# Performance work log

Hardware: AMD Instinct MI355X
Metric: run time of the kernel (lower is better)

Reference implementation:

```python
import math
import jax
import jax.numpy as jnp
from jax import lax

D_MODEL = 1024
BATCH = 32
SEQ = 2048
DEPTH = 4

GRID_W = 64
CTX_LEN = 256
N_MIXERS = 4
EPS = 1e-6
ROPE_THETA = 10000.0
Q_BLOCK = 128
NEG_INF = -1e30

MLA_HEADS = 16
MLA_NOPE = 64
MLA_ROPE = 32
MLA_QK = MLA_NOPE + MLA_ROPE
MLA_V = 64
MLA_Q_LORA = 384
MLA_KV_LORA = 256

S5_GROUP = 16
S5_GROUPS = D_MODEL // S5_GROUP
S5_STATE = 64
S5_DT_MIN = 1e-3
S5_DT_MAX = 1e-1

NA_HEADS = 16
NA_HEAD_DIM = D_MODEL // NA_HEADS
NA_WIN_H = 8
NA_WIN_W = 16

GQA_HEADS = 8
GQA_KV_HEADS = 2
GQA_HEAD_DIM = D_MODEL // GQA_HEADS

FFN_HIDDEN = -(-(8 * D_MODEL) // (3 * 256)) * 256


def rmsnorm(x, g):
    xf = x.astype(jnp.float32)
    y = xf * lax.rsqrt(jnp.mean(xf * xf, axis=-1, keepdims=True) + EPS)
    return (y * g.astype(jnp.float32)).astype(x.dtype)


def modulate(x, g, shift, scale):
    return rmsnorm(x, g) * (1 + scale) + shift


def ada_terms(cvec, w, b):
    m = jax.nn.silu(cvec) @ w + b
    return jnp.split(m[..., None, :], 6, axis=-1)


def swiglu(h, w_in, w_out):
    a, b = jnp.split(h @ w_in, 2, axis=-1)
    return (jax.nn.silu(a) * b) @ w_out


def axial_rope_tables(n_tokens, rot_dim):
    t = jnp.arange(n_tokens, dtype=jnp.int32)
    axis_dim = rot_dim // 2
    inv_freq = ROPE_THETA ** (-jnp.arange(0, axis_dim, 2, dtype=jnp.float32) / axis_dim)

    def table(pos):
        ang = pos.astype(jnp.float32)[:, None] * inv_freq[None, :]
        return jnp.cos(ang), jnp.sin(ang)

    return table(t // GRID_W), table(t % GRID_W)


def rotate_pairs(x, cos, sin):
    d2 = x.shape[-1] // 2
    x1, x2 = x[..., :d2], x[..., d2:]
    c, s = cos[:, None, :], sin[:, None, :]
    return jnp.concatenate([x1 * c - x2 * s, x1 * s + x2 * c], axis=-1).astype(x.dtype)


def apply_axial_rope(x, tables):
    (cos_r, sin_r), (cos_c, sin_c) = tables
    half = x.shape[-1] // 2
    return jnp.concatenate([rotate_pairs(x[..., :half], cos_r, sin_r),
                            rotate_pairs(x[..., half:], cos_c, sin_c)], axis=-1)


def ctx_attention(q, k, v):
    B, C, H, dk = q.shape
    Hk = k.shape[2]
    qg = q.reshape(B, C, Hk, H // Hk, dk)
    s = jnp.einsum('bqkgd,bnkd->bkgqn', qg, k).astype(jnp.float32) * (dk ** -0.5)
    p = jax.nn.softmax(s, axis=-1).astype(v.dtype)
    o = jnp.einsum('bkgqn,bnkd->bqkgd', p, v)
    return o.reshape(B, C, H, v.shape[-1])


def latent_attention(q, kc, vc, kl, vl):
    B, S, H, dk = q.shape
    Hk = kl.shape[2]
    G = H // Hk
    dv = vl.shape[-1]
    k = jnp.concatenate([kc, kl], axis=1)
    v = jnp.concatenate([vc, vl], axis=1)
    nb = S // Q_BLOCK
    qb = q.reshape(B, nb, Q_BLOCK, Hk, G, dk).transpose(1, 0, 2, 3, 4, 5)
    scale = dk ** -0.5

    def one_block(qi):
        s = jnp.einsum('bqkgd,bnkd->bkgqn', qi, k).astype(jnp.float32) * scale
        p = jax.nn.softmax(s, axis=-1).astype(v.dtype)
        return jnp.einsum('bkgqn,bnkd->bqkgd', p, v)

    o = lax.map(one_block, qb)
    return o.transpose(1, 0, 2, 3, 4, 5).reshape(B, S, H, dv)


def qk_normed_qkv(h, w_qkv, n_q, n_kv, dh, g_qn, g_kn, tables, need_q):
    B, L, _ = h.shape
    q_cols = n_q * dh
    if need_q:
        z = h @ w_qkv
        q = rmsnorm(z[..., :q_cols].reshape(B, L, n_q, dh), g_qn)
        kv = z[..., q_cols:]
    else:
        q = None
        kv = h @ w_qkv[:, q_cols:]
    k = rmsnorm(kv[..., :n_kv * dh].reshape(B, L, n_kv, dh), g_kn)
    v = kv[..., n_kv * dh:].reshape(B, L, n_kv, dh)
    if tables is not None:
        k = apply_axial_rope(k, tables)
        if need_q:
            q = apply_axial_rope(q, tables)
    return q, k, v


def mla_queries(h, w_in, g_q, w_uq, g_qn, tables):
    B, L, _ = h.shape
    cq = rmsnorm(h @ w_in[:, :MLA_Q_LORA], g_q)
    q = rmsnorm((cq @ w_uq).reshape(B, L, MLA_HEADS, MLA_QK), g_qn)
    if tables is not None:
        q = jnp.concatenate([q[..., :MLA_NOPE], apply_axial_rope(q[..., MLA_NOPE:], tables)], axis=-1)
    return q


def mla_keys_values(h, w_in, g_kv, w_ukv, g_kn, tables):
    B, L, _ = h.shape
    z = h @ w_in[:, MLA_Q_LORA:]
    ckv = rmsnorm(z[..., :MLA_KV_LORA], g_kv)
    k_rope = jnp.broadcast_to(z[..., None, MLA_KV_LORA:], (B, L, MLA_HEADS, MLA_ROPE))
    kv = (ckv @ w_ukv).reshape(B, L, MLA_HEADS, MLA_NOPE + MLA_V)
    k = rmsnorm(jnp.concatenate([kv[..., :MLA_NOPE], k_rope], axis=-1), g_kn)
    if tables is not None:
        k = jnp.concatenate([k[..., :MLA_NOPE], apply_axial_rope(k[..., MLA_NOPE:], tables)], axis=-1)
    return k, kv[..., MLA_NOPE:]


def mla_mixer(hc, hl, w_in, g_q, g_kv, w_uq, w_ukv, g_qn, g_kn, w_o, tables, ctx_out):
    B, S, _ = hl.shape
    kc, vc = mla_keys_values(hc, w_in, g_kv, w_ukv, g_kn, None)
    kl, vl = mla_keys_values(hl, w_in, g_kv, w_ukv, g_kn, tables)
    ql = mla_queries(hl, w_in, g_q, w_uq, g_qn, tables)
    yl = latent_attention(ql, kc, vc, kl, vl).reshape(B, S, MLA_HEADS * MLA_V) @ w_o
    yc = None
    if ctx_out:
        qc = mla_queries(hc, w_in, g_q, w_uq, g_qn, None)
        yc = ctx_attention(qc, kc, vc).reshape(B, hc.shape[1], MLA_HEADS * MLA_V) @ w_o
    return yc, yl


def s5_discretise(a_re, a_im, log_dt, b_re, b_im):
    f32 = jnp.float32
    a_re, a_im = a_re.astype(f32), a_im.astype(f32)
    b_re, b_im = b_re.astype(f32), b_im.astype(f32)
    dt = jnp.exp(log_dt.astype(f32))[:, None]
    mag = jnp.exp(dt * a_re)
    ab_re = mag * jnp.cos(dt * a_im)
    ab_im = mag * jnp.sin(dt * a_im)
    den = a_re * a_re + a_im * a_im
    nr = ab_re - 1.0
    f_re = (nr * a_re + ab_im * a_im) / den
    f_im = (ab_im * a_re - nr * a_im) / den
    bb_re = f_re[..., None] * b_re - f_im[..., None] * b_im
    bb_im = f_re[..., None] * b_im + f_im[..., None] * b_re
    return ab_re, ab_im, bb_re, bb_im


def complex_affine_combine(e1, e2):
    a1r, a1i, b1r, b1i = e1
    a2r, a2i, b2r, b2i = e2
    return (a2r * a1r - a2i * a1i, a2r * a1i + a2i * a1r,
            a2r * b1r - a2i * b1i + b2r, a2r * b1i + a2i * b1r + b2i)


def s5_scan(ab_re, ab_im, bu_re, bu_im, reverse):
    L = bu_re.shape[1]
    a_re = jnp.broadcast_to(ab_re, (1, L) + ab_re.shape)
    a_im = jnp.broadcast_to(ab_im, (1, L) + ab_im.shape)
    _, _, h_re, h_im = lax.associative_scan(complex_affine_combine, (a_re, a_im, bu_re, bu_im),
                                            reverse=reverse, axis=1)
    return h_re, h_im


def s5_drive(u, bb_re, bb_im):
    return (jnp.einsum('blgc,gpc->blgp', u, bb_re), jnp.einsum('blgc,gpc->blgp', u, bb_im))


def s5_readout(h_re, h_im, c_re, c_im):
    return jnp.einsum('blgp,gcp->blgc', h_re, c_re) - jnp.einsum('blgp,gcp->blgc', h_im, c_im)


def s5_glu(y, w_glu):
    g = jax.nn.gelu(y)
    a, b = jnp.split(g @ w_glu, 2, axis=-1)
    return a * jax.nn.sigmoid(b)


def s5_mixer(hc, hl, a_re, a_im, log_dt, b_re, b_im, c_re, c_im, d_skip, w_glu, ctx_out):
    f32 = jnp.float32
    B, S, D = hl.shape
    C = hc.shape[1]
    uc = hc.astype(f32).reshape(B, C, S5_GROUPS, S5_GROUP)
    ul = hl.astype(f32).reshape(B, S, S5_GROUPS, S5_GROUP)
    yl = d_skip.astype(f32) * hl.astype(f32)
    yc = d_skip.astype(f32) * hc.astype(f32) if ctx_out else None
    for direction in range(2):
        reverse = direction == 1
        ab_re, ab_im, bb_re, bb_im = s5_discretise(a_re[direction], a_im[direction], log_dt[direction],
                                                   b_re[direction], b_im[direction])
        cr, ci = c_re[direction].astype(f32), c_im[direction].astype(f32)
        bc_re, bc_im = s5_drive(uc, bb_re, bb_im)
        sc_re, sc_im = s5_scan(ab_re, ab_im, bc_re, bc_im, reverse)
        edge_c = 0 if reverse else C - 1
        h0_re, h0_im = sc_re[:, edge_c], sc_im[:, edge_c]
        bl_re, bl_im = s5_drive(ul, bb_re, bb_im)
        edge_l = S - 1 if reverse else 0
        bl_re = bl_re.at[:, edge_l].add(ab_re * h0_re - ab_im * h0_im)
        bl_im = bl_im.at[:, edge_l].add(ab_re * h0_im + ab_im * h0_re)
        sl_re, sl_im = s5_scan(ab_re, ab_im, bl_re, bl_im, reverse)
        yl = yl + s5_readout(sl_re, sl_im, cr, ci).reshape(B, S, D)
        if ctx_out:
            yc = yc + s5_readout(sc_re, sc_im, cr, ci).reshape(B, C, D)
    out_l = s5_glu(yl.astype(hl.dtype), w_glu)
    out_c = s5_glu(yc.astype(hc.dtype), w_glu) if ctx_out else None
    return out_c, out_l


def na_mixer(hc, hl, w_qkv, g_qn, g_kn, rpb, w_o, ctx_out):
    B, S, _ = hl.shape
    rows = S // GRID_W
    kh = min(NA_WIN_H, rows)
    qc, kc, vc = qk_normed_qkv(hc, w_qkv, NA_HEADS, NA_HEADS, NA_HEAD_DIM, g_qn, g_kn, None, ctx_out)
    ql, kl, vl = qk_normed_qkv(hl, w_qkv, NA_HEADS, NA_HEADS, NA_HEAD_DIM, g_qn, g_kn, None, True)
    grid = (B, rows, GRID_W, NA_HEADS, NA_HEAD_DIM)
    q_grid, k_grid, v_grid = ql.reshape(grid), kl.reshape(grid), vl.reshape(grid)
    j = jnp.arange(GRID_W)
    col_start = jnp.clip(j - NA_WIN_W // 2, 0, GRID_W - NA_WIN_W)
    col_ok = (j[None, :] >= col_start[:, None]) & (j[None, :] < col_start[:, None] + NA_WIN_W)
    col_idx = jnp.clip(j[None, :] - j[:, None] + NA_WIN_W - 1, 0, 2 * NA_WIN_W - 2)
    key_ok = jnp.broadcast_to(col_ok[:, None, :], (GRID_W, kh, GRID_W)).reshape(GRID_W, kh * GRID_W)
# ... rest of the reference not shown
```

## Files before the change

### kernel.hip

```cpp
#include <hip/hip_runtime.h>
#include <hip/hip_cooperative_groups.h>
#include <cstdio>
#include <cstring>
namespace cg = cooperative_groups;

#define DI __device__ __forceinline__
#define LAS __attribute__((address_space(3)))
typedef unsigned short bf16_t;
typedef short bf16x8 __attribute__((ext_vector_type(8)));
typedef short s16x4 __attribute__((ext_vector_type(4)));
typedef float f32x4 __attribute__((ext_vector_type(4)));
typedef float f32x16 __attribute__((ext_vector_type(16)));
typedef unsigned u32x4 __attribute__((ext_vector_type(4)));
typedef unsigned u32x2 __attribute__((ext_vector_type(2)));
typedef __bf16 bf2_t __attribute__((ext_vector_type(2)));
typedef float f2_t __attribute__((ext_vector_type(2)));

constexpr int NB = 32, SEQ = 2048, CTXL = 256, TT = 2304, NR = NB * TT, DM = 1024, FH = 2816;
constexpr float EPS = 1e-6f, LOG2E = 1.4426950408889634f, L2_10000 = 13.287712379549449f;
constexpr int LDS_BYTES = 133120 + 64;

enum { I_X, I_C, I_CTX, I_CCTX, I_ADAW, I_ADAB, I_NMIX, I_NFFN, I_FWIN, I_FWOUT,
       I_MWIN, I_MGQ, I_MGKV, I_MWUQ, I_MWUKV, I_MGQN, I_MGKN, I_MWO,
       I_SARE, I_SAIM, I_SLDT, I_SBRE, I_SBIM, I_SCRE, I_SCIM, I_SD, I_SWGLU,
// ... 89 lines not shown
                bf16_t* rowp = O + (size_t)(row0 + ai * HALF + m * 16) * ldc;
#pragma unroll
                for (int bj = 0; bj < 2; ++bj) {
                    const int c = col0 + bj * HALF; const int cc = remap ? (c >> 7) * 160 + (c & 127) : c;
                    const f32x4 v0 = acc[ai][bj][m][0], v1 = acc[ai][bj][m][1];
                    *(u32x4*)(rowp + cc) = (u32x4){pk_bf16(v0[0], v0[1]), pk_bf16(v0[2], v0[3]), pk_bf16(v1[0], v1[1]), pk_bf16(v1[2], v1[3])};
                }
            }
    }
};
struct EpiSwiglu {
    static constexpr bool PERM = true;
    bf16_t* O; int ldc;
    DI void operator()(const f32x4 (&acc)[2][2][4][2], const Unit& u, int wr, int wc, int fr, int fq) const {
        const int row0 = u.pm * BM + wr * 64 + fr, col0 = u.pn * HALF + wc * 32 + 8 * fq;
#pragma unroll
        for (int ai = 0; ai < 2; ++ai)
#pragma unroll
            for (int m = 0; m < 4; ++m) {
                float v[8];
#pragma unroll
                for (int n = 0; n < 2; ++n)
#pragma unroll
                    for (int i = 0; i < 4; ++i) v[n * 4 + i] = silu_f(acc[ai][0][m][n][i]) * acc[ai][1][m][n][i];
                *(u32x4*)(O + (size_t)(row0 + ai * HALF + m * 16) * ldc + col0) = pack8(v);
            }
    }
};
struct EpiGluRes {
    static constexpr bool PERM = true;
    float* lat; float* xc; const float* ada; int gidx;
    DI void operator()(const f32x4 (&acc)[2][2][4][2], const Unit& u, int wr, int wc, int fr, int fq) const {
        float* base = tile_res_base(lat, xc, u.pm);
        const float* gate = ada + (size_t)tile_ada_row(u.pm) * 6144 + gidx * 1024;
        const int col0 = u.pn * HALF + wc * 32 + 8 * fq;
        const f32x4 g0 = *(const f32x4*)(gate + col0), g1 = *(const f32x4*)(gate + col0 + 4);
#pragma unroll
        for (int ai = 0; ai < 2; ++ai)
#pragma unroll
            for (int m = 0; m < 4; ++m) {
                float* rp = base + ((size_t)(ai * HALF + wr * 64 + m * 16 + fr) << 10) + col0;
                f32x4 x0 = *(f32x4*)rp, x1 = *(f32x4*)(rp + 4);
#pragma unroll
                for (int i = 0; i < 4; ++i) {
                    x0[i] += g0[i] * (acc[ai][0][m][0][i] * sigmoid_f(acc[ai][1][m][0][i]));
                    x1[i] += g1[i] * (acc[ai][0][m][1][i] * sigmoid_f(acc[ai][1][m][1][i]));
                }
                *(f32x4*)rp = x0; *(f32x4*)(rp + 4) = x1;
            }
    }
};
struct EpiRes {
    static constexpr bool PERM = false;
    float* lat; float* xc; const float* ada; int gidx;
    DI void operator()(const f32x4 (&acc)[2][2][4][2], const Unit& u, int wr, int wc, int fr, int fq) const {
        float* base = tile_res_base(lat, xc, u.pm);
        const float* gate = ada + (size_t)tile_ada_row(u.pm) * 6144 + gidx * 1024;
        const int col0 = u.pn * BM + wc * 32 + 4 * fq;
        f32x4 gv[2][2];
#pragma unroll
        for (int bj = 0; bj < 2; ++bj)
#pragma unroll
            for (int n = 0; n < 2; ++n) gv[bj][n] = *(const f32x4*)(gate + col0 + bj * HALF + n * 16);
#pragma unroll
        for (int ai = 0; ai < 2; ++ai)
#pragma unroll
            for (int m = 0; m < 4; ++m) {
                float* rp = base + ((size_t)(ai * HALF + wr * 64 + m * 16 + fr) << 10) + col0;
#pragma unroll
                for (int bj = 0; bj < 2; ++bj)
#pragma unroll
                    for (int n = 0; n < 2; ++n) {
                        f32x4 x = *(f32x4*)(rp + bj * HALF + n * 16);
                        x += gv[bj][n] * acc[ai][bj][m][n];
                        *(f32x4*)(rp + bj * HALF + n * 16) = x;
                    }
            }
    }
};

template <class Epi>
DI void gemm_phase(LAS unsigned char* lds, const Gemm g, const Order& S, const Epi& E) {
    const int TIDX = otid(); const int BIDX = obid(); (void)TIDX; (void)BIDX;
    const int tid = TIDX, wid = __builtin_amdgcn_readfirstlane(tid >> 6), lane = tid & 63, wr = wid >> 2, wc = wid & 3, fr = lane & 15, fq = lane >> 4;
    const int K = g.K, nt = K / BK;
    unsigned voffA[2], voffB[2];
#pragma unroll
    for (int i = 0; i < 2; ++i) { int R, C; stage_rc(tid * 16 + i * 8192, R, C); const int Rb = Epi::PERM ? ((R & ~31) + perm32(R & 31)) : R;
        voffA[i] = (unsigned)(R * g.lda + C) * 2u; voffB[i] = (unsigned)(Rb * K + C) * 2u; }
    const size_t kstep = (size_t)(BK * 2);
    const size_t hstep = (size_t)HALF * K * 2, hstepA = (size_t)HALF * g.lda * 2;
    const size_t tstep = 2 * hstep, tstepA = 2 * hstepA;
    const unsigned ldsw = (unsigned)wid * 1024u;
    const int aoff = lds_byte(wr * 64 + fr, fq * 8), boff = lds_byte(wc * 32 + fr, fq * 8);
#define PG8_SA(b, h) (((b) * 2 + (h)) * HTB)
#define PG8_SB(b, h) ((4 + (b) * 2 + (h)) * HTB)
#define PG8_STAGE(bufoff, gbase, voff) do { _Pragma("unroll") for (int _i = 0; _i < 2; ++_i) \
        __builtin_amdgcn_global_load_lds((const unsigned*)((const char*)(gbase) + (voff)[_i]), (LAS unsigned*)(lds + (bufoff) + ldsw + _i * 8192), 16, 0, 0); } while (0)
#define PG8_LDA(dst, b, h) do { _Pragma("unroll") for (int m = 0; m < 4; ++m) _Pragma("unroll") for (int k = 0; k < 2; ++k) dst[m][k] = *(const LAS bf16x8*)(lds + PG8_SA(b, h) + aoff + m * 2048 + k * 1024); } while (0)
#define PG8_LDB(dst, b, h) do { _Pragma("unroll") for (int n = 0; n < 2; ++n) _Pragma("unroll") for (int k = 0; k < 2; ++k) dst[n][k] = *(const LAS bf16x8*)(lds + PG8_SB(b, h) + boff + n * 2048 + k * 1024); } while (0)
#define PG8_MMA(ai, bj, At, Bt) do { __builtin_amdgcn_s_setprio(1); _Pragma("unroll") for (int m = 0; m < 4; ++m) _Pragma("unroll") for (int n = 0; n < 2; ++n) _Pragma("unroll") for (int k = 0; k < 2; ++k) \
        acc[ai][bj][m][n] = __builtin_amdgcn_mfma_f32_16x16x32_bf16(Bt[n][k], At[m][k], acc[ai][bj][m][n], 0, 0, 0); __builtin_amdgcn_s_setprio(0); } while (0)
#define PG8_WAIT_V(n) asm volatile("s_waitcnt vmcnt(" #n ")" ::: "memory")
#define PG8_WAIT_L(n) asm volatile("s_waitcnt lgkmcnt(" #n ")" ::: "memory")
#define PG8_BAR __builtin_amdgcn_s_barrier()
#define PG8_SCHED __builtin_amdgcn_sched_barrier(0)
    Unit cur, nxt; int ui = 0;
    if (!S.next(0, cur)) return;
    f32x4 acc[2][2][4][2];
#pragma unroll
    for (int a = 0; a < 2; ++a)
#pragma unroll
        for (int b = 0; b < 2; ++b)
#pragma unroll
            for (int m = 0; m < 4; ++m)
#pragma unroll
                for (int n = 0; n < 2; ++n) acc[a][b][m][n] = (f32x4){0.f, 0.f, 0.f, 0.f};
    bf16x8 At[4][2], B0[2][2], B1[2][2];
    const char* cA = (const char*)g.A + (size_t)cur.pm * tstepA; const char* cB = (const char*)g.Bt + (size_t)cur.pn * tstep;
    PG8_STAGE(PG8_SB(0, 0), cB, voffB); PG8_STAGE(PG8_SA(0, 0), cA, voffA); PG8_STAGE(PG8_SB(0, 1), cB + hstep, voffB); PG8_STAGE(PG8_SA(0, 1), cA + hstepA, voffA);
    if (wr == 1) PG8_BAR;
    PG8_WAIT_V(4); PG8_BAR;
    PG8_STAGE(PG8_SB(1, 0), cB + kstep, voffB); PG8_STAGE(PG8_SA(1, 0), cA + kstep, voffA); PG8_STAGE(PG8_SB(1, 1), cB + hstep + kstep, voffB);
    PG8_WAIT_V(6); PG8_BAR;
    for (;;) {
        const bool has_next = S.next(ui + 1, nxt);
// ... 220 lines not shown
DI void mla_r2(bf16_t* QB, bf16_t* KV, const bf16_t* Z, const float* gqn, const float* gkn) {
    const int TIDX = otid(); const int BIDX = obid(); (void)TIDX; (void)BIDX;
    const int wave = TIDX >> 6, lane = TIDX & 63, hd = lane >> 2, sub = lane & 3;
    for (int row = BIDX * 8 + wave; row < NR; row += gridDim.x * 8) {
        const int b = row / TT, t = row - b * TT; const bool latent = t >= CTXL; const int s = t - CTXL;
        const bf16_t* z = Z + (size_t)row * 768;
        bf16_t* qp = QB + (size_t)row * 1536 + hd * 96;
        bf16_t* kp = KV + (size_t)row * 2560 + hd * 160;
        unsigned zq[3];
#pragma unroll
        for (int i = 0; i < 3; ++i) zq[i] = *(const unsigned*)(z + lane * 6 + 2 * i);
        const u32x2 zk = *(const u32x2*)(z + 384 + lane * 4);
        const u32x4 q0 = *(const u32x4*)(qp + sub * 16), q1 = *(const u32x4*)(qp + sub * 16 + 8), q2 = *(const u32x4*)(qp + 64 + sub * 8);
        const u32x4 k0 = *(const u32x4*)(kp + sub * 16), k1 = *(const u32x4*)(kp + sub * 16 + 8);
        const u32x4 v0 = *(const u32x4*)(kp + 64 + sub * 16), v1 = *(const u32x4*)(kp + 64 + sub * 16 + 8);
        const u32x4 k2 = *(const u32x4*)(z + 640 + sub * 8);
        asm volatile("s_waitcnt vmcnt(0)" ::: "memory");
        float sq0 = 0.f, sk0 = 0.f;
#pragma unroll
        for (int i = 0; i < 3; ++i) { const float a0 = bf_lo(zq[i]), a1 = bf_hi(zq[i]); sq0 += a0 * a0 + a1 * a1; }
        { const float a0 = bf_lo(zk[0]), a1 = bf_hi(zk[0]), a2 = bf_lo(zk[1]), a3 = bf_hi(zk[1]); sk0 = a0 * a0 + a1 * a1 + a2 * a2 + a3 * a3; }
        sq0 = wsum(sq0); sk0 = wsum(sk0);
        const float rq0 = rsqrtf(sq0 * (1.f / 384.f) + EPS), rk0 = rsqrtf(sk0 * (1.f / 256.f) + EPS);
        float qn[16], qr[8], kn[16], kr[8], vv[16];
        unpack8(q0, qn); unpack8(q1, qn + 8); unpack8(q2, qr);
        unpack8(k0, kn); unpack8(k1, kn + 8); unpack8(k2, kr);
        unpack8(v0, vv); unpack8(v1, vv + 8);
#pragma unroll
        for (int i = 0; i < 16; ++i) { qn[i] *= rq0; kn[i] *= rk0; vv[i] *= rk0; }
#pragma unroll
        for (int i = 0; i < 8; ++i) qr[i] *= rq0;
        float sq = 0.f, sk = 0.f;
#pragma unroll
        for (int i = 0; i < 16; ++i) { sq += qn[i] * qn[i]; sk += kn[i] * kn[i]; }
#pragma unroll
        for (int i = 0; i < 8; ++i) { sq += qr[i] * qr[i]; sk += kr[i] * kr[i]; }
        sq += __shfl_xor(sq, 1); sq += __shfl_xor(sq, 2);
        sk += __shfl_xor(sk, 1); sk += __shfl_xor(sk, 2);
        const float rq = rsqrtf(sq * (1.f / 96.f) + EPS), rk = rsqrtf(sk * (1.f / 96.f) + EPS);
#pragma unroll
        for (int i = 0; i < 16; ++i) { qn[i] *= rq * gqn[sub * 16 + i]; kn[i] *= rk * gkn[sub * 16 + i]; }
#pragma unroll
        for (int i = 0; i < 8; ++i) { qr[i] *= rq * gqn[64 + sub * 8 + i]; kr[i] *= rk * gkn[64 + sub * 8 + i]; }
        if (latent) { mla_rope8(qr, sub, s); mla_rope8(kr, sub, s); }
        *(u32x4*)(qp + sub * 16) = pack8(qn); *(u32x4*)(qp + sub * 16 + 8) = pack8(qn + 8); *(u32x4*)(qp + 64 + sub * 8) = pack8(qr);
        *(u32x4*)(kp + sub * 16) = pack8(kn); *(u32x4*)(kp + sub * 16 + 8) = pack8(kn + 8); *(u32x4*)(kp + 64 + sub * 8) = pack8(kr);
        *(u32x4*)(kp + 96 + sub * 16) = pack8(vv); *(u32x4*)(kp + 96 + sub * 16 + 8) = pack8(vv + 8);
    }
}

template <int HD, int LPH, int ROPE>
DI void headnorm_phase(bf16_t* X, int stride, int nq, int koff, int nk, const float* gq, const float* gk) {
    const int TIDX = otid(); const int BIDX = obid(); (void)TIDX; (void)BIDX;
    constexpr int HPP = 64 / LPH;
    const int wave = TIDX >> 6, lane = TIDX & 63, sub = lane % LPH, hl = lane / LPH;
    for (int row = BIDX * 8 + wave; row < NR; row += gridDim.x * 8) {
        const int b = row / TT, t = row - b * TT; const bool latent = t >= CTXL; const int s = t - CTXL;
        for (int pass = 0; pass < 2; ++pass) {
            const int nh = pass ? nk : nq, base = pass ? koff : 0; const float* g = pass ? gk : gq;
            for (int h0 = 0; h0 < nh; h0 += HPP) {
                const int hd = h0 + hl; const bool act = hd < nh;
                bf16_t* ptr = X + (size_t)row * stride + base + hd * HD + sub * 16;
                u32x4 u0 = (u32x4){0, 0, 0, 0}, u1 = (u32x4){0, 0, 0, 0};
                if (act) { u0 = *(const u32x4*)ptr; u1 = *(const u32x4*)(ptr + 8); }
                float v[16]; unpack8(u0, v); unpack8(u1, v + 8);
                float ss = 0.f;
#pragma unroll
                for (int i = 0; i < 16; ++i) ss += v[i] * v[i];
#pragma unroll
                for (int o = 1; o < LPH; o <<= 1) ss += __shfl_xor(ss, o);
                const float rr = rsqrtf(ss * (1.f / HD) + EPS);
#pragma unroll
                for (int i = 0; i < 16; ++i) v[i] *= rr * g[sub * 16 + i];
                if (ROPE) {
                    if (latent) {
                        const int axis = sub >> 2; const bool isx2 = (sub >> 1) & 1;
                        const float pos = (float)(axis ? (s & 63) : (s >> 6));
#pragma unroll
                        for (int i = 0; i < 16; ++i) {
                            const float other = __shfl_xor(v[i], 2);
                            const int fi = (sub & 1) * 16 + i;
                            const float ang = pos * fexp2(-(float)fi * (L2_10000 / 32.f));
                            const float c = __cosf(ang), sn = __sinf(ang);
                            v[i] = isx2 ? (other * sn + v[i] * c) : (v[i] * c - other * sn);
                        }
                    }
                }
                if (act) { *(u32x4*)ptr = pack8(v); *(u32x4*)(ptr + 8) = pack8(v + 8); }
            }
        }
    }
}

struct AttnArgs { const bf16_t* Q; const bf16_t* K; const bf16_t* V; bf16_t* O; int qs, qh, ks, kh, vs, vh, nheads, gshift, ctx_out; const float* rpb; float sc; };

template <int DK, int DV, int NA>
DI void attn_phase(LAS unsigned char* lds, const AttnArgs a) {
    const int TIDX = otid(); const int BIDX = obid(); (void)TIDX; (void)BIDX;
    constexpr int KROW = DK * 2 + 16, VROW = DV * 2 + 16;
    constexpr int KBUF = 64 * KROW, VBUF = 64 * VROW;
    constexpr int OFFK = 0, OFFV = 2 * KBUF, OFFR = OFFV + 2 * VBUF;
    constexpr int KCH = DK / 8, VCH = DV / 8, NKC = 64 * KCH, NVC = 64 * VCH;
    constexpr int KPT = (NKC + 511) / 512, VPT = (NVC + 511) / 512;
    constexpr int NK0 = DK / 16, NQG = NK0 / 2;
    const int tid = TIDX, wave = __builtin_amdgcn_readfirstlane(tid >> 6), lane = tid & 63, r = lane & 31, hh = lane >> 5;
    const int i16 = lane & 15, tq = i16 >> 2, tp = i16 & 3, blk = (lane >> 4) & 1;
    const int nlat = NB * a.nheads * 8, ntot = nlat + (a.ctx_out ? NB * a.nheads : 0);
    LAS float* rpbL = (LAS float*)(lds + OFFR);
    for (int item = BIDX; item < ntot; item += gridDim.x) {
        int b, h, qb = 0; const bool isctx = item >= nlat;
        if (!isctx) { const int R = item >> 8, u = item & 255; const int qp = (R * 8 + (u & 7)) * 4 + (u >> 6); qb = (u >> 3) & 7; h = qp % a.nheads; b = qp / a.nheads; }
        else { const int bh = item - nlat; h = bh % a.nheads; b = bh / a.nheads; }
        const int hk = h >> a.gshift;
        const size_t rb = (size_t)b * TT;
        const bf16_t* Kb = a.K + hk * a.kh; const bf16_t* Vb = a.V + hk * a.vh;
        int ntiles = isctx ? 4 : 36, rlo = 0, wi = 0, wr0 = 0, c0 = 0;
        if (NA) {
            if (!isctx) { const int i0 = qb * 4; rlo = clampi(i0 - 4, 0, 24); const int rhi = clampi(i0 - 1, 0, 24) + 8; ntiles = 4 + rhi - rlo;
                wi = i0 + (wave >> 1); wr0 = clampi(wi - 4, 0, 24); c0 = (wave & 1) * 32; }
            if (tid < 465) rpbL[64 + tid] = a.rpb[h * 465 + tid] * LOG2E;
        }
        const size_t qrow = rb + (isctx ? 0 : 256 + qb * 256) + wave * 32 + r;
        bf16x8 qf[DK / 16];
#pragma unroll
        for (int k0 = 0; k0 < DK / 16; ++k0) qf[k0] = *(const bf16x8*)(a.Q + qrow * a.qs + h * a.qh + k0 * 16 + hh * 8);
        u32x4 kreg[KPT], vreg[VPT];
#define ATT_TILE_ROW(j) ((NA && (j) >= 4) ? rb + 256 + (size_t)(rlo + (j) - 4) * 64 : rb + (size_t)(j) * 64)
#define ATT_GLOADK(j) do { const size_t _tr = ATT_TILE_ROW(j); \
        _Pragma("unroll") for (int _i = 0; _i < KPT; ++_i) { const int _c = tid + _i * 512; if (_c < NKC) { const int _row = _c / KCH, _cc = _c - _row * KCH; kreg[_i] = *(const u32x4*)(Kb + (_tr + _row) * a.ks + _cc * 8); } } } while (0)
#define ATT_GLOADV(j) do { const size_t _tr = ATT_TILE_ROW(j); \
        _Pragma("unroll") for (int _i = 0; _i < VPT; ++_i) { const int _c = tid + _i * 512; if (_c < NVC) { const int _row = _c / VCH, _cc = _c - _row * VCH; vreg[_i] = *(const u32x4*)(Vb + (_tr + _row) * a.vs + _cc * 8); } } } while (0)
#define ATT_LSTOREK(buf) do { \
        _Pragma("unroll") for (int _i = 0; _i < KPT; ++_i) { const int _c = tid + _i * 512; if (_c < NKC) { const int _row = _c / KCH, _cc = _c - _row * KCH; *(LAS u32x4*)(lds + OFFK + (buf) * KBUF + _row * KROW + _cc * 16) = kreg[_i]; } } } while (0)
#define ATT_LSTOREV(buf) do { \
        _Pragma("unroll") for (int _i = 0; _i < VPT; ++_i) { const int _c = tid + _i * 512; if (_c < NVC) { const int _row = _c / VCH, _cc = _c - _row * VCH; *(LAS u32x4*)(lds + OFFV + (buf) * VBUF + _row * VROW + _cc * 16) = vreg[_i]; } } } while (0)
#define ATT_KFRAG(buf, idx) (*(const LAS bf16x8*)(lds + OFFK + (buf) * KBUF + (((idx) / NK0) * 32 + r) * KROW + ((idx) % NK0) * 32 + hh * 16))
#define ATT_QK(dst, buf) do { \
        _Pragma("unroll") for (int _x = 0; _x < 2 * NK0; ++_x) { const bf16x8 kf = ATT_KFRAG(buf, _x); \
            dst[_x / NK0] = __builtin_amdgcn_mfma_f32_32x32x16_bf16(kf, qf[_x % NK0], (_x % NK0) == 0 ? zero16 : dst[_x / NK0], 0, 0, 0); } } while (0)
#define ATT_ACTIVE(j) (!(NA && (j) >= 4) || ((rlo + (j) - 4 >= wr0) && (rlo + (j) - 4 < wr0 + 8)))
#define ATT_TILE(j, S, SN) do { \
        if ((j) + 2 < ntiles) ATT_GLOADK((j) + 2); \
        if ((j) + 1 < ntiles) ATT_GLOADV((j) + 1); \
        if (ATT_ACTIVE(j)) { \
            const int nb = ((j) + 1) & 1; \
            const LAS unsigned char* Vt = lds + OFFV + ((j) & 1) * VBUF; \
            bf16x8 kfr[2][NQG]; \
            _Pragma("unroll") for (int q = 0; q < NQG; ++q) kfr[0][q] = ATT_KFRAG(nb, q); \
            float mx = m_run; \
            if (NA && (j) >= 4) { \
                const int kr = rlo + (j) - 4; \
                const int ri = kr - wi + 7, qj = c0 + r, cs = clampi(qj - 8, 0, 48); \
                const LAS float* bp = rpbL + 64 + ri * 31 + (4 * hh - qj + 15); \
                const int vb = 4 * hh - cs; \
                _Pragma("unroll") for (int kb = 0; kb < 2; ++kb) \
                    _Pragma("unroll") for (int i = 0; i < 16; ++i) { \
                        const int ci = kb * 32 + (i & 3) + 8 * (i >> 2); \
                        const bool valid = (unsigned)(vb + ci) < 16u; \
                        const float x = valid ? __builtin_fmaf(S[kb][i], a.sc, bp[ci]) : -1e30f; \
                        S[kb][i] = x; mx = fmaxf(mx, x); } \
                mx = fmaxf(mx, __shfl_xor(mx, 32)); \
            } else { \
                float mr = -1e30f; \
                _Pragma("unroll") for (int kb = 0; kb < 2; ++kb) \
                    _Pragma("unroll") for (int i = 0; i < 16; ++i) mr = fmaxf(mr, S[kb][i]); \
                mr = fmaxf(mr, __shfl_xor(mr, 32)); \
                mx = fmaxf(mx, mr * a.sc); \
            } \
            if (__any(mx != m_run)) { \
                const float alpha = fexp2(m_run - mx); \
                lsum *= alpha; \
                _Pragma("unroll") for (int d = 0; d < DV / 32; ++d) \
                    _Pragma("unroll") for (int i = 0; i < 16; ++i) o[d][i] *= alpha; \
            } \
            m_run = mx; \
            __builtin_amdgcn_sched_barrier(0); \
            _Pragma("unroll") for (int grp = 0; grp < 4; ++grp) { \
                const int kb = grp >> 1, st = grp & 1; \
                if (grp < 3) { _Pragma("unroll") for (int q = 0; q < NQG; ++q) kfr[(grp + 1) & 1][q] = ATT_KFRAG(nb, (grp + 1) * NQG + q); } \
                bf16x8 vf[DV / 32]; \
                _Pragma("unroll") for (int d = 0; d < DV / 32; ++d) { \
                    const LAS unsigned char* ad = Vt + (kb * 32 + 16 * st + 4 * hh + tq) * VROW + (d * 32 + 16 * blk + 4 * tp) * 2; \
                    const s16x4 lo = __builtin_amdgcn_ds_read_tr16_b64_v4i16((LAS s16x4*)ad); \
                    const s16x4 hi = __builtin_amdgcn_ds_read_tr16_b64_v4i16((LAS s16x4*)(ad + 8 * VROW)); \
                    vf[d] = __builtin_shufflevector(lo, hi, 0, 1, 2, 3, 4, 5, 6, 7); } \
                _Pragma("unroll") for (int q = 0; q < NQG; ++q) { const int idx = grp * NQG + q; \
                    SN[idx / NK0] = __builtin_amdgcn_mfma_f32_32x32x16_bf16(kfr[grp & 1][q], qf[idx % NK0], (idx % NK0) == 0 ? zero16 : SN[idx / NK0], 0, 0, 0); } \
                __builtin_amdgcn_sched_barrier(0); \
                float pp[8]; \
                _Pragma("unroll") for (int i = 0; i < 8; ++i) { \
                    pp[i] = (NA && (j) >= 4) ? fexp2(S[kb][8 * st + i] - mx) : fexp2(__builtin_fmaf(S[kb][8 * st + i], a.sc, -mx)); lsum += pp[i]; } \
                const bf16x8 pf = __builtin_bit_cast(bf16x8, pack8(pp)); \
                __builtin_amdgcn_sched_barrier(0); \
                _Pragma("unroll") for (int d = 0; d < DV / 32; ++d) o[d] = __builtin_amdgcn_mfma_f32_32x32x16_bf16(vf[d], pf, o[d], 0, 0, 0); \
                __builtin_amdgcn_sched_barrier(0); \
            } \
        } else { \
            ATT_QK(SN, ((j) + 1) & 1); \
        } \
        if ((j) + 2 < ntiles) ATT_LSTOREK((j) & 1); \
        if ((j) + 1 < ntiles) ATT_LSTOREV(((j) + 1) & 1); \
        __syncthreads(); } while (0)
        ATT_GLOADK(0); ATT_GLOADV(0); ATT_LSTOREK(0); ATT_LSTOREV(0);
        ATT_GLOADK(1); ATT_LSTOREK(1);
        __syncthreads();
        f32x16 o[DV / 32];
#pragma unroll
        for (int d = 0; d < DV / 32; ++d)
#pragma unroll
            for (int i = 0; i < 16; ++i) o[d][i] = 0.f;
        f32x16 zero16;
#pragma unroll
        for (int i = 0; i < 16; ++i) zero16[i] = 0.f;
        float m_run = -1e30f, lsum = 0.f;
        f32x16 s[2], sn[2];
        ATT_QK(s, 0);
        __syncthreads();
        for (int j = 0; j < ntiles; j += 2) {
            ATT_TILE(j, s, sn);
            if (j + 1 < ntiles) ATT_TILE(j + 1, sn, s);
        }
        lsum += __shfl_xor(lsum, 32);
        const float inv = frcp(lsum);
        bf16_t* orow = a.O + (qrow << 10) + h * DV;
#pragma unroll
        for (int d = 0; d < DV / 32; ++d)
#pragma unroll
            for (int g = 0; g < 4; ++g)
                *(u32x2*)(orow + d * 32 + 8 * g + 4 * hh) = (u32x2){pk_bf16(o[d][4 * g] * inv, o[d][4 * g + 1] * inv), pk_bf16(o[d][4 * g + 2] * inv, o[d][4 * g + 3] * inv)};
#undef ATT_TILE_ROW
#undef ATT_GLOADK
#undef ATT_GLOADV
#undef ATT_LSTOREK
#undef ATT_LSTOREV
#undef ATT_KFRAG
#undef ATT_QK
#undef ATT_ACTIVE
#undef ATT_TILE
    }
}

DI void s5_scan_phase(LAS unsigned char* lds, const Params& p, bf16_t* H, float* YF) {
    const int TIDX = otid(); const int BIDX = obid(); (void)TIDX; (void)BIDX;
    const int wave = __builtin_amdgcn_readfirstlane(TIDX >> 6), lane = TIDX & 63;
    LAS float* BU = (LAS float*)(lds + wave * 12800);
    LAS bf16_t* Hh = (LAS bf16_t*)(lds + wave * 12800 + 8448);
    const int l15 = lane & 15, l4 = lane >> 4;
    for (int item = BIDX * 8 + wave; item < NB * 64; item += gridDim.x * 8) {
        const int g = item & 63, b = item >> 6;
        const float dsk = p.in[I_SD][g * 16 + l15];
        for (int dir = 0; dir < 2; ++dir) {
            const int pg = dir * 64 + g;
            const float dt = __expf(p.in[I_SLDT][pg]);
            const float* are = p.in[I_SARE] + pg * 64; const float* aim = p.in[I_SAIM] + pg * 64;
            float abr, abi;
            { const float ar = are[lane], ai = aim[lane]; const float mag = __expf(dt * ar); abr = mag * __cosf(dt * ai); abi = mag * __sinf(dt * ai); }
            bf16x8 bfr[8], cfr[4];
#pragma unroll
            for (int nt = 0; nt < 8; ++nt) {
                const int st = (nt & 3) * 16 + l15;
                const float ar = are[st], ai = aim[st]; const float mag = __expf(dt * ar);
                const float er = mag * __cosf(dt * ai), ei = mag * __sinf(dt * ai);
                const float den = ar * ar + ai * ai, nr = er - 1.f;
                const float fre = (nr * ar + ei * ai) / den, fim = (ei * ar - nr * ai) / den;
                float bb[8];
#pragma unroll
                for (int j = 0; j < 8; ++j) bb[j] = 0.f;
                if (lane < 32) {
                    const float* br = p.in[I_SBRE] + ((size_t)pg * 64 + st) * 16 + l4 * 8; const float* bi = p.in[I_SBIM] + ((size_t)pg * 64 + st) * 16 + l4 * 8;
#pragma unroll
                    for (int j = 0; j < 8; ++j) bb[j] = (nt < 4) ? (fre * br[j] - fim * bi[j]) : (fre * bi[j] + fim * br[j]);
                }
                bfr[nt] = __builtin_bit_cast(bf16x8, pack8(bb));
            }
#pragma unroll
            for (int kk = 0; kk < 4; ++kk) {
                const int k = (kk & 1) * 32 + l4 * 8;
                const float* cp = (kk < 2 ? p.in[I_SCRE] : p.in[I_SCIM]) + ((size_t)pg * 16 + l15) * 64 + k;
                float cc[8];
#pragma unroll
                for (int j = 0; j < 8; ++j) cc[j] = (kk < 2) ? cp[j] : -cp[j];
                cfr[kk] = __builtin_bit_cast(bf16x8, pack8(cc));
            }
            float hr = 0.f, hi = 0.f;
            for (int j = 0; j < 144; ++j) {
                const int tb = dir ? (j < 16 ? 16 * (15 - j) : 256 + 16 * (143 - j)) : 16 * j;
                const size_t row0 = (size_t)b * TT + tb;
                bf16x8 uf = (bf16x8){0, 0, 0, 0, 0, 0, 0, 0};
                if (lane < 32) uf = *(const bf16x8*)(H + ((row0 + l15) << 10) + g * 16 + l4 * 8);
#pragma unroll
                for (int nt = 0; nt < 8; ++nt) {
                    const f32x4 acc = __builtin_amdgcn_mfma_f32_16x16x32_bf16(uf, bfr[nt], (f32x4){0.f, 0.f, 0.f, 0.f}, 0, 0, 0);
#pragma unroll
                    for (int i = 0; i < 4; ++i) BU[(l4 * 4 + i) * 132 + nt * 16 + l15] = acc[i];
                }
                float bur[16], bui[16];
#pragma unroll
                for (int tt = 0; tt < 16; ++tt) { bur[tt] = BU[tt * 132 + lane]; bui[tt] = BU[tt * 132 + 64 + lane]; }
                if (dir) {
#pragma unroll
                    for (int tt = 15; tt >= 0; --tt) {
                        const float nhr = abr * hr - abi * hi + bur[tt], nhi = abr * hi + abi * hr + bui[tt];
                        hr = nhr; hi = nhi;
                        const unsigned pr = pk_bf16(hr, hi);
                        Hh[tt * 136 + lane] = (bf16_t)(pr & 0xffffu); Hh[tt * 136 + 64 + lane] = (bf16_t)(pr >> 16);
                    }
                } else {
#pragma unroll
                    for (int tt = 0; tt < 16; ++tt) {
                        const float nhr = abr * hr - abi * hi + bur[tt], nhi = abr * hi + abi * hr + bui[tt];
                        hr = nhr; hi = nhi;
                        const unsigned pr = pk_bf16(hr, hi);
                        Hh[tt * 136 + lane] = (bf16_t)(pr & 0xffffu); Hh[tt * 136 + 64 + lane] = (bf16_t)(pr >> 16);
                    }
                }
                f32x4 ya = (f32x4){0.f, 0.f, 0.f, 0.f};
#pragma unroll
                for (int kk = 0; kk < 4; ++kk) {
                    const bf16x8 af = *(const LAS bf16x8*)(Hh + l15 * 136 + kk * 32 + l4 * 8);
                    ya = __builtin_amdgcn_mfma_f32_16x16x32_bf16(af, cfr[kk], ya, 0, 0, 0);
                }
                if (dir == 0) {
#pragma unroll
                    for (int i = 0; i < 4; ++i) YF[((row0 + l4 * 4 + i) << 10) + g * 16 + l15] = ya[i];
                } else {
#pragma unroll
                    for (int i = 0; i < 4; ++i) {
                        const size_t o = ((row0 + l4 * 4 + i) << 10) + g * 16 + l15;
                        const float u = __uint_as_float(((unsigned)H[o]) << 16);
                        const float y = gelu_tanh(dsk * u + YF[o] + ya[i]);
                        H[o] = (bf16_t)(pk_bf16(y, 0.f) & 0xffffu);
                    }
                }
            }
        }
    }
}

#define XB_TMO      128
#define XB_XCNT(j)  (256  + 64 * (j))
#define XB_XSUB(j)  (1280 + 64 * (j))
#define XB_XGEN(j)  (2304 + 64 * (j))
#define XB_TOP      3328
#define XB_TOPGEN   3392
#define XCD_BAR_WORDS 3456
#define XB_SPIN_CAP (1u << 18)
DI unsigned xb_ld(unsigned* p)              { return __hip_atomic_load(p, __ATOMIC_RELAXED, __HIP_MEMORY_SCOPE_AGENT); }
DI unsigned xb_add(unsigned* p, unsigned v) { return __hip_atomic_fetch_add(p, v, __ATOMIC_RELAXED, __HIP_MEMORY_SCOPE_AGENT); }
DI unsigned xb_xcc_id() { return (unsigned)__builtin_amdgcn_s_getreg((3 << 11) | 20) & 0xFu; }
#define XB_SPIN(cond, bar) do { unsigned _sp = 0; while (cond) { __builtin_amdgcn_s_sleep(1); \
    if ((++_sp & 255u) == 0u) { if (xb_ld(&(bar)[XB_TMO])) break; if (_sp > XB_SPIN_CAP) { atomicAdd(&(bar)[XB_TMO], 1u); break; } } } } while (0)
struct XcdBarrier { unsigned* bar; unsigned x; volatile LAS unsigned* st; };
DI XcdBarrier xcd_barrier_post(unsigned* bar, volatile LAS unsigned* st) {
    XcdBarrier b; b.bar = bar; b.x = xb_xcc_id(); b.st = st;
    if (threadIdx.x == 0) (void)xb_add(&bar[XB_XCNT(b.x)], 1u);
    return b;
}
DI void xcd_barrier_complete(unsigned* bar, unsigned x, unsigned& nloc, unsigned& nx) {
    const unsigned G = gridDim.x * gridDim.y * gridDim.z;
    unsigned sum, cnt, mine, sp = 0u;
    for (;;) {
        sum = 0u; cnt = 0u; mine = 0u;
#pragma unroll
        for (unsigned j = 0; j < 16; ++j) { const unsigned c = xb_ld(&bar[XB_XCNT(j)]); sum += c; cnt += (c > 0u) ? 1u : 0u; mine = (j == x) ? c : mine; }
        if (sum == G) break;
        __builtin_amdgcn_s_sleep(1);
        if ((++sp & 255u) == 0u) { if (xb_ld(&bar[XB_TMO])) break; if (sp > XB_SPIN_CAP) { atomicAdd(&bar[XB_TMO], 1u); break; } }
    }
    nloc = mine > 0u ? mine : 1u; nx = cnt > 0u ? cnt : 1u;
}
DI void xcd_barrier(const XcdBarrier& b) {
    asm volatile("s_waitcnt vmcnt(0)" ::: "memory");
    __syncthreads();
    if (threadIdx.x == 0) {
        unsigned* bar = b.bar;
        __builtin_amdgcn_s_waitcnt(0);
        unsigned nloc = b.st[0], nx = b.st[1];
        if (nloc == 0u) { xcd_barrier_complete(bar, b.x, nloc, nx); b.st[0] = nloc; b.st[1] = nx; }
        const unsigned old = xb_add(&bar[XB_XSUB(b.x)], 1u);
        const unsigned gen = old / nloc;
        if (old + 1u == (gen + 1u) * nloc) {
            __builtin_amdgcn_fence(__ATOMIC_RELEASE, "agent");
            asm volatile("s_waitcnt vmcnt(0)" ::: "memory");
            const unsigned og = xb_add(&bar[XB_TOP], 1u);
            const unsigned tg = og / nx;
            if (og + 1u == (tg + 1u) * nx) xb_add(&bar[XB_TOPGEN], 1u);
            else XB_SPIN(xb_ld(&bar[XB_TOPGEN]) == tg, bar);
            __builtin_amdgcn_fence(__ATOMIC_ACQUIRE, "agent");
            xb_add(&bar[XB_XGEN(b.x)], 1u);
            asm volatile("s_waitcnt vmcnt(0)" ::: "memory");
        } else {
            XB_SPIN(xb_ld(&bar[XB_XGEN(b.x)]) == gen, bar);
            __builtin_amdgcn_fence(__ATOMIC_ACQUIRE, "agent");
            asm volatile("s_waitcnt vmcnt(0)" ::: "memory");
        }
    }
    __syncthreads();
}

__global__ void __launch_bounds__(512, 2) mega(const Params p) {
    extern __shared__ __attribute__((aligned(16))) unsigned char shm[];
    LAS unsigned char* lds = (LAS unsigned char*)shm;
    cg::grid_group grid = cg::this_grid();
    LAS unsigned* xbst = (LAS unsigned*)(lds + 133120);
    if (threadIdx.x < 4) xbst[threadIdx.x] = 0u;
    __syncthreads();
    const XcdBarrier xb = xcd_barrier_post((unsigned*)(p.ws + OFF_BAR), (volatile LAS unsigned*)xbst);
    unsigned char* ws = p.ws;
    float* ADA = (float*)(ws + OFF_ADA);
    float* XC = (float*)(ws + OFF_XC);
    bf16_t* HB = (bf16_t*)(ws + OFF_HB);
    float* LAT = p.out;
    int pid = 0;
#define PH_BEGIN if (pid >= p.ph_lo && pid < p.ph_hi) {
#define PH_END if (pid + 1 < p.ph_hi) { if (pid == 0) grid.sync(); else xcd_barrier(xb); } } ++pid;

    PH_BEGIN
    {
        phase0(lds, p, ADA, (unsigned*)(ws + OFF_BAR + 14336));
    }
    PH_END

    for (int layer = 0; layer < 4; ++layer) {
        const float* ada = ADA + (size_t)layer * 33 * 6144;
        const int last = layer == 3;
        PH_BEGIN
        norm_phase(layer == 0 ? p.in[I_X] : LAT, layer == 0 ? p.in[I_CTX] : XC, LAT, XC, layer == 0, p.in[I_NMIX] + layer * 1024, ada, 0, HB, false);
        PH_END
        if (layer == 0) {
            bf16_t* Z = (bf16_t*)(ws + OFF_Z); bf16_t* KV = (bf16_t*)(ws + OFF_KV); bf16_t* QB = (bf16_t*)(ws + OFF_QB);
            PH_BEGIN
            run_gemm(lds, HB, 1024, (const bf16_t*)(ws + OFF_WMI), 768, 1024, 0, pg8::EpiStore{Z, 768, 0});
            PH_END
            PH_BEGIN
            run_gemm(lds, Z, 768, (const bf16_t*)(ws + OFF_WUQ), 1536, 384, 0, pg8::EpiStore{QB, 1536, 0});
            run_gemm(lds, Z + 384, 768, (const bf16_t*)(ws + OFF_WUKV), 2048, 256, 0, pg8::EpiStore{KV, 2560, 1});
            PH_END
            PH_BEGIN
            mla_r2(QB, KV, Z, p.in[I_MGQN], p.in[I_MGKN]);
            PH_END
            PH_BEGIN
            attn_phase<96, 64, 0>(lds, AttnArgs{QB, KV, KV + 96, HB, 1536, 96, 2560, 160, 2560, 160, 16, 0, 1, nullptr, 0.10206207261596575f * LOG2E});
            PH_END
            PH_BEGIN
            run_gemm(lds, HB, 1024, (const bf16_t*)(ws + OFF_WMO), 1024, 1024, 0, pg8::EpiRes{LAT, XC, ada, 2});
            PH_END
        } else if (layer == 1) {
            float* YF = (float*)(ws + OFF_BIG);
            PH_BEGIN
            s5_scan_phase(lds, p, HB, YF);
            PH_END
            PH_BEGIN
            run_gemm(lds, HB, 1024, (const bf16_t*)(ws + OFF_WGLU), 2048, 1024, 0, pg8::EpiGluRes{LAT, XC, ada, 2});
            PH_END
        } else if (layer == 2) {
            bf16_t* QKV = (bf16_t*)(ws + OFF_BIG);
            PH_BEGIN
            run_gemm(lds, HB, 1024, (const bf16_t*)(ws + OFF_WNQ), 3072, 1024, 0, pg8::EpiStore{QKV, 3072, 0});
            PH_END
            PH_BEGIN
            headnorm_phase<64, 4, 0>(QKV, 3072, 16, 1024, 16, p.in[I_NGQN], p.in[I_NGKN]);
            PH_END
            PH_BEGIN
            attn_phase<64, 64, 1>(lds, AttnArgs{QKV, QKV + 1024, QKV + 2048, HB, 3072, 64, 3072, 64, 3072, 64, 16, 0, 1, p.in[I_NRPB], 0.125f * LOG2E});
            PH_END
            PH_BEGIN
            run_gemm(lds, HB, 1024, (const bf16_t*)(ws + OFF_WNO), 1024, 1024, 0, pg8::EpiRes{LAT, XC, ada, 2});
            PH_END
        } else {
            bf16_t* QKV = (bf16_t*)(ws + OFF_BIG);
            PH_BEGIN
            run_gemm(lds, HB, 1024, (const bf16_t*)(ws + OFF_WGQ), 1536, 1024, 0, pg8::EpiStore{QKV, 1536, 0});
            PH_END
            PH_BEGIN
            headnorm_phase<128, 8, 1>(QKV, 1536, 8, 1024, 2, p.in[I_GGQN], p.in[I_GGKN]);
            PH_END
            PH_BEGIN
            attn_phase<128, 128, 0>(lds, AttnArgs{QKV, QKV + 1024, QKV + 1280, HB, 1536, 128, 1536, 128, 1536, 128, 8, 2, 0, nullptr, 0.08838834764831845f * LOG2E});
            PH_END
            PH_BEGIN
            run_gemm(lds, HB, 1024, (const bf16_t*)(ws + OFF_WGO), 1024, 1024, 1, pg8::EpiRes{LAT, XC, ada, 2});
            PH_END
        }
        bf16_t* ACT = (bf16_t*)(ws + OFF_BIG);
        PH_BEGIN
        norm_phase(LAT, XC, LAT, XC, false, p.in[I_NFFN] + layer * 1024, ada, 3, HB, last);
        PH_END
        PH_BEGIN
        run_gemm(lds, HB, 1024, (const bf16_t*)(ws + OFF_WFI + layer * SZ_WFI), 5632, 1024, last, pg8::EpiSwiglu{ACT, FH});
        PH_END
        PH_BEGIN
        run_gemm(lds, ACT, 2816, (const bf16_t*)(ws + OFF_WFO + layer * SZ_WFO), 1024, 2816, last, pg8::EpiRes{LAT, XC, ada, 5});
        PH_END
    }
}

extern "C" void kernel_launch(void* const* d_in, const int* in_sizes, int n_in, void* d_out, int out_size, void* d_ws, size_t ws_size, hipStream_t stream) {
    static int grid_blocks = 0;
    if (!grid_blocks) {
        hipFuncSetAttribute((const void*)mega, hipFuncAttributeMaxDynamicSharedMemorySize, LDS_BYTES);
        int dev = 0, cus = 0, per_cu = 0;
        hipGetDevice(&dev);
        hipDeviceGetAttribute(&cus, hipDeviceAttributeMultiprocessorCount, dev);
        hipOccupancyMaxActiveBlocksPerMultiprocessor(&per_cu, mega, 512, LDS_BYTES);
        if (per_cu < 1) per_cu = 1;
        grid_blocks = cus * 1;
    }
    if (ws_size < WS_NEED) fprintf(stderr, "workspace too small: %zu < %zu\n", ws_size, (size_t)WS_NEED);
    Params p; memset(&p, 0, sizeof(p));
    for (int i = 0; i < N_IN; ++i) p.in[i] = (const float*)d_in[i];
    p.out = (float*)d_out; p.ws = (unsigned char*)d_ws; p.ph_lo = 0; p.ph_hi = 1000;
    hipMemsetAsync((unsigned char*)d_ws + OFF_BAR, 0, 16384, stream);
    void* args[] = {&p};
    hipError_t e = hipLaunchCooperativeKernel((const void*)mega, dim3(grid_blocks), dim3(512), args, LDS_BYTES, stream);
    if (e != hipSuccess) fprintf(stderr, "cooperative launch failed: %s (grid %d)\n", hipGetErrorString(e), grid_blocks);
}
```

Measured before the change: 12.45 ms.

## Fold input copy into residual epilogue, bf16 S5 scratch, prefetch and lazy softmax rescale

Several unrelated changes are bundled together. The layer-0 norm phase no longer copies x/ctx into the residual buffers, so the first residual GEMM epilogue reads the original inputs directly. The S5 forward-scan scratch is stored as bf16 instead of fp32, and the next input tile and the backward-direction operands are prefetched one step ahead. Headnorm batches loads for two rows before computing. The attention softmax skips rescaling unless the running max grows by more than 8 (log2 units). Together these aim to cut memory traffic and latency stalls, at the cost of bf16 rounding of the intermediate scan output and larger exponent ranges in the lazy rescale.

```diff
diff --git a/kernel.hip b/kernel.hip
--- a/kernel.hip
+++ b/kernel.hip
@@ -165,9 +165,10 @@
 };
 struct EpiRes {
     static constexpr bool PERM = false;
-    float* lat; float* xc; const float* ada; int gidx;
+    float* lat; float* xc; const float* ada; int gidx; const float* lat_in; const float* xc_in;
     DI void operator()(const f32x4 (&acc)[2][2][4][2], const Unit& u, int wr, int wc, int fr, int fq) const {
         float* base = tile_res_base(lat, xc, u.pm);
+        const float* base_in = tile_res_base((float*)lat_in, (float*)xc_in, u.pm);
         const float* gate = ada + (size_t)tile_ada_row(u.pm) * 6144 + gidx * 1024;
         const int col0 = u.pn * BM + wc * 32 + 4 * fq;
         f32x4 gv[2][2];
@@ -180,11 +181,12 @@
 #pragma unroll
             for (int m = 0; m < 4; ++m) {
                 float* rp = base + ((size_t)(ai * HALF + wr * 64 + m * 16 + fr) << 10) + col0;
+                const float* rpi = base_in + ((size_t)(ai * HALF + wr * 64 + m * 16 + fr) << 10) + col0;
 #pragma unroll
                 for (int bj = 0; bj < 2; ++bj)
 #pragma unroll
                     for (int n = 0; n < 2; ++n) {
-                        f32x4 x = *(f32x4*)(rp + bj * HALF + n * 16);
+                        f32x4 x = *(const f32x4*)(rpi + bj * HALF + n * 16);
                         x += gv[bj][n] * acc[ai][bj][m][n];
                         *(f32x4*)(rp + bj * HALF + n * 16) = x;
                     }
@@ -511,26 +513,39 @@
 template <int HD, int LPH, int ROPE>
 DI void headnorm_phase(bf16_t* X, int stride, int nq, int koff, int nk, const float* gq, const float* gk) {
     const int TIDX = otid(); const int BIDX = obid(); (void)TIDX; (void)BIDX;
-    constexpr int HPP = 64 / LPH;
     const int wave = TIDX >> 6, lane = TIDX & 63, sub = lane % LPH, hl = lane / LPH;
-    for (int row = BIDX * 8 + wave; row < NR; row += gridDim.x * 8) {
-        const int b = row / TT, t = row - b * TT; const bool latent = t >= CTXL; const int s = t - CTXL;
-        for (int pass = 0; pass < 2; ++pass) {
-            const int nh = pass ? nk : nq, base = pass ? koff : 0; const float* g = pass ? gk : gq;
-            for (int h0 = 0; h0 < nh; h0 += HPP) {
-                const int hd = h0 + hl; const bool act = hd < nh;
-                bf16_t* ptr = X + (size_t)row * stride + base + hd * HD + sub * 16;
-                u32x4 u0 = (u32x4){0, 0, 0, 0}, u1 = (u32x4){0, 0, 0, 0};
-                if (act) { u0 = *(const u32x4*)ptr; u1 = *(const u32x4*)(ptr + 8); }
-                float v[16]; unpack8(u0, v); unpack8(u1, v + 8);
+    const int rstep = gridDim.x * 8;
+    for (int row = BIDX * 8 + wave; row < NR; row += 2 * rstep) {
+        u32x4 u[2][2][2];
+#pragma unroll
+        for (int rr = 0; rr < 2; ++rr)
+#pragma unroll
+            for (int pass = 0; pass < 2; ++pass) {
+                const int r2 = row + rr * rstep;
+                const bool act = (r2 < NR) && (hl < (pass ? nk : nq));
+                const bf16_t* ptr = X + (size_t)r2 * stride + (pass ? koff : 0) + hl * HD + sub * 16;
+                u[rr][pass][0] = (u32x4){0, 0, 0, 0}; u[rr][pass][1] = (u32x4){0, 0, 0, 0};
+                if (act) { u[rr][pass][0] = *(const u32x4*)ptr; u[rr][pass][1] = *(const u32x4*)(ptr + 8); }
+            }
+        asm volatile("s_waitcnt vmcnt(0)" ::: "memory");
+#pragma unroll
+        for (int rr = 0; rr < 2; ++rr) {
+            const int r2 = row + rr * rstep;
+            const int b = r2 / TT, t = r2 - b * TT; const bool latent = t >= CTXL; const int s = t - CTXL;
+#pragma unroll
+            for (int pass = 0; pass < 2; ++pass) {
+                const bool act = (r2 < NR) && (hl < (pass ? nk : nq));
+                const float* g = pass ? gk : gq;
+                bf16_t* ptr = X + (size_t)r2 * stride + (pass ? koff : 0) + hl * HD + sub * 16;
+                float v[16]; unpack8(u[rr][pass][0], v); unpack8(u[rr][pass][1], v + 8);
                 float ss = 0.f;
 #pragma unroll
                 for (int i = 0; i < 16; ++i) ss += v[i] * v[i];
 #pragma unroll
                 for (int o = 1; o < LPH; o <<= 1) ss += __shfl_xor(ss, o);
-                const float rr = rsqrtf(ss * (1.f / HD) + EPS);
-#pragma unroll
-                for (int i = 0; i < 16; ++i) v[i] *= rr * g[sub * 16 + i];
+                const float rr_ = rsqrtf(ss * (1.f / HD) + EPS);
+#pragma unroll
+                for (int i = 0; i < 16; ++i) v[i] *= rr_ * g[sub * 16 + i];
                 if (ROPE) {
                     if (latent) {
                         const int axis = sub >> 2; const bool isx2 = (sub >> 1) & 1;
@@ -626,13 +641,14 @@
                 mr = fmaxf(mr, __shfl_xor(mr, 32)); \
                 mx = fmaxf(mx, mr * a.sc); \
             } \
-            if (__any(mx != m_run)) { \
+            if (__any(mx > m_run + 8.f)) {     \
                 const float alpha = fexp2(m_run - mx); \
                 lsum *= alpha; \
                 _Pragma("unroll") for (int d = 0; d < DV / 32; ++d) \
                     _Pragma("unroll") for (int i = 0; i < 16; ++i) o[d][i] *= alpha; \
+                m_run = mx; \
             } \
-            m_run = mx; \
+            mx = m_run; \
             __builtin_amdgcn_sched_barrier(0); \
             _Pragma("unroll") for (int grp = 0; grp < 4; ++grp) { \
                 const int kb = grp >> 1, st = grp & 1; \
@@ -699,7 +715,7 @@
     }
 }
 
-DI void s5_scan_phase(LAS unsigned char* lds, const Params& p, bf16_t* H, float* YF) {
+DI void s5_scan_phase(LAS unsigned char* lds, const Params& p, bf16_t* H, bf16_t* YF) {
     const int TIDX = otid(); const int BIDX = obid(); (void)TIDX; (void)BIDX;
     const int wave = __builtin_amdgcn_readfirstlane(TIDX >> 6), lane = TIDX & 63;
     LAS float* BU = (LAS float*)(lds + wave * 12800);
@@ -742,11 +758,22 @@
                 cfr[kk] = __builtin_bit_cast(bf16x8, pack8(cc));
             }
             float hr = 0.f, hi = 0.f;
+#define S5_TB(j) (dir ? ((j) < 16 ? 16 * (15 - (j)) : 256 + 16 * (143 - (j))) : 16 * (j))
+            bf16x8 ufn = (bf16x8){0, 0, 0, 0, 0, 0, 0, 0};
+            if (lane < 32) ufn = *(const bf16x8*)(H + (((size_t)b * TT + S5_TB(0) + l15) << 10) + g * 16 + l4 * 8);
             for (int j = 0; j < 144; ++j) {
-                const int tb = dir ? (j < 16 ? 16 * (15 - j) : 256 + 16 * (143 - j)) : 16 * j;
+                const int tb = S5_TB(j);
                 const size_t row0 = (size_t)b * TT + tb;
-                bf16x8 uf = (bf16x8){0, 0, 0, 0, 0, 0, 0, 0};
-                if (lane < 32) uf = *(const bf16x8*)(H + ((row0 + l15) << 10) + g * 16 + l4 * 8);
+                const bf16x8 uf = ufn;
+                if (lane < 32 && j + 1 < 144) ufn = *(const bf16x8*)(H + (((size_t)b * TT + S5_TB(j + 1) + l15) << 10) + g * 16 + l4 * 8);
+                float yfv[4], uv[4];
+                if (dir) {
+#pragma unroll
+                    for (int i = 0; i < 4; ++i) {
+                        const size_t o = ((row0 + l4 * 4 + i) << 10) + g * 16 + l15;
+                        yfv[i] = __uint_as_float(((unsigned)YF[o]) << 16); uv[i] = __uint_as_float(((unsigned)H[o]) << 16);
+                    }
+                }
 #pragma unroll
                 for (int nt = 0; nt < 8; ++nt) {
                     const f32x4 acc = __builtin_amdgcn_mfma_f32_16x16x32_bf16(uf, bfr[nt], (f32x4){0.f, 0.f, 0.f, 0.f}, 0, 0, 0);
@@ -781,13 +808,12 @@
                 }
                 if (dir == 0) {
 #pragma unroll
-                    for (int i = 0; i < 4; ++i) YF[((row0 + l4 * 4 + i) << 10) + g * 16 + l15] = ya[i];
+                    for (int i = 0; i < 4; ++i) YF[((row0 + l4 * 4 + i) << 10) + g * 16 + l15] = (bf16_t)(pk_bf16(ya[i], 0.f) & 0xffffu);
                 } else {
 #pragma unroll
                     for (int i = 0; i < 4; ++i) {
                         const size_t o = ((row0 + l4 * 4 + i) << 10) + g * 16 + l15;
-                        const float u = __uint_as_float(((unsigned)H[o]) << 16);
-                        const float y = gelu_tanh(dsk * u + YF[o] + ya[i]);
+                        const float y = gelu_tanh(dsk * uv[i] + yfv[i] + ya[i]);
                         H[o] = (bf16_t)(pk_bf16(y, 0.f) & 0xffffu);
                     }
                 }
@@ -884,7 +910,7 @@
         const float* ada = ADA + (size_t)layer * 33 * 6144;
         const int last = layer == 3;
         PH_BEGIN
-        norm_phase(layer == 0 ? p.in[I_X] : LAT, layer == 0 ? p.in[I_CTX] : XC, LAT, XC, layer == 0, p.in[I_NMIX] + layer * 1024, ada, 0, HB, false);
+        norm_phase(layer == 0 ? p.in[I_X] : LAT, layer == 0 ? p.in[I_CTX] : XC, LAT, XC, false, p.in[I_NMIX] + layer * 1024, ada, 0, HB, false);
         PH_END
         if (layer == 0) {
             bf16_t* Z = (bf16_t*)(ws + OFF_Z); bf16_t* KV = (bf16_t*)(ws + OFF_KV); bf16_t* QB = (bf16_t*)(ws + OFF_QB);
@@ -902,10 +928,10 @@
             attn_phase<96, 64, 0>(lds, AttnArgs{QB, KV, KV + 96, HB, 1536, 96, 2560, 160, 2560, 160, 16, 0, 1, nullptr, 0.10206207261596575f * LOG2E});
             PH_END
             PH_BEGIN
-            run_gemm(lds, HB, 1024, (const bf16_t*)(ws + OFF_WMO), 1024, 1024, 0, pg8::EpiRes{LAT, XC, ada, 2});
+            run_gemm(lds, HB, 1024, (const bf16_t*)(ws + OFF_WMO), 1024, 1024, 0, pg8::EpiRes{LAT, XC, ada, 2, p.in[I_X], p.in[I_CTX]});
             PH_END
         } else if (layer == 1) {
-            float* YF = (float*)(ws + OFF_BIG);
+            bf16_t* YF = (bf16_t*)(ws + OFF_BIG);
             PH_BEGIN
             s5_scan_phase(lds, p, HB, YF);
             PH_END
@@ -924,7 +950,7 @@
             attn_phase<64, 64, 1>(lds, AttnArgs{QKV, QKV + 1024, QKV + 2048, HB, 3072, 64, 3072, 64, 3072, 64, 16, 0, 1, p.in[I_NRPB], 0.125f * LOG2E});
             PH_END
             PH_BEGIN
-            run_gemm(lds, HB, 1024, (const bf16_t*)(ws + OFF_WNO), 1024, 1024, 0, pg8::EpiRes{LAT, XC, ada, 2});
+            run_gemm(lds, HB, 1024, (const bf16_t*)(ws + OFF_WNO), 1024, 1024, 0, pg8::EpiRes{LAT, XC, ada, 2, LAT, XC});
             PH_END
         } else {
             bf16_t* QKV = (bf16_t*)(ws + OFF_BIG);
@@ -938,7 +964,7 @@
             attn_phase<128, 128, 0>(lds, AttnArgs{QKV, QKV + 1024, QKV + 1280, HB, 1536, 128, 1536, 128, 1536, 128, 8, 2, 0, nullptr, 0.08838834764831845f * LOG2E});
             PH_END
             PH_BEGIN
-            run_gemm(lds, HB, 1024, (const bf16_t*)(ws + OFF_WGO), 1024, 1024, 1, pg8::EpiRes{LAT, XC, ada, 2});
+            run_gemm(lds, HB, 1024, (const bf16_t*)(ws + OFF_WGO), 1024, 1024, 1, pg8::EpiRes{LAT, XC, ada, 2, LAT, XC});
             PH_END
         }
         bf16_t* ACT = (bf16_t*)(ws + OFF_BIG);
@@ -949,7 +975,7 @@
         run_gemm(lds, HB, 1024, (const bf16_t*)(ws + OFF_WFI + layer * SZ_WFI), 5632, 1024, last, pg8::EpiSwiglu{ACT, FH});
         PH_END
         PH_BEGIN
-        run_gemm(lds, ACT, 2816, (const bf16_t*)(ws + OFF_WFO + layer * SZ_WFO), 1024, 2816, last, pg8::EpiRes{LAT, XC, ada, 5});
+        run_gemm(lds, ACT, 2816, (const bf16_t*)(ws + OFF_WFO + layer * SZ_WFO), 1024, 2816, last, pg8::EpiRes{LAT, XC, ada, 5, LAT, XC});
         PH_END
     }
 }
```

Result: faster. 12.09 ms (-2.9%).
